# Kernel tuning notes

Measured on AMD Instinct MI355X. Metric: run time of the kernel, lower is better.

## Reference

```python
"""Hybrid decoder layer (Griffin-style gated parallel merge of three token mixers + squared-ReLU MLP).

Inputs:  x (BATCH, SEQ, D_MODEL) float32 residual stream, mem (BATCH, MEM_LEN, D_MODEL) float32 memory tokens,
         positions (BATCH, SEQ) int32 absolute token positions (used by rotary), plus per-layer parameters
         stacked along a leading DEPTH axis.
Output:  (BATCH, SEQ, D_MODEL) residual stream after DEPTH layers.

Per layer:
  h = RMSNorm(x)
  z = h @ W_in   (one combined projection; columns partitioned among: gMLP u|v, MLA q-latent | kv-latent | shared rope key,
                  memory cross-attention queries, and three per-channel branch gates)
  branch A: chunked causal gMLP spatial gating  u * (tril(W_s) v + b)  over 128-position chunks, 4 channel groups
  branch B: multi-head latent attention (low-rank q and kv, decoupled shared rotary key), QK-norm, causal
  branch C: cross-attention (4 heads) into RMSNorm(mem), QK-norm
  each branch -> its own projection to D_MODEL; merged = sum_b sigmoid(gate_b) * y_b ; x += merged @ W_out
  x += relu(RMSNorm(x) @ W1)^2 @ W2
"""
import math
import jax, jax.numpy as jnp
from jax import lax

D_MODEL = 1024
BATCH = 32
SEQ = 2048
DEPTH = 1

MEM_LEN = 256
MEM_HEADS = 4
MEM_HEAD_DIM = 128
GM_WIDTH = D_MODEL // 2
GM_CHUNK = 128
GM_GROUPS = 4
GM_GROUP_W = GM_WIDTH // GM_GROUPS
MLA_HEADS = 8
MLA_NOPE = 128
MLA_ROPE = 64
MLA_V = 128
Q_LORA = 384
KV_LORA = 256
ROPE_BASE = 10000.0
Q_BLOCK = 128
D_FF = 4 * D_MODEL
N_BRANCH = 3
EPS = 1e-6
W_GM = 2 * GM_WIDTH
W_MLA = Q_LORA + KV_LORA + MLA_ROPE
W_MEMQ = MEM_HEADS * MEM_HEAD_DIM
W_GATE = N_BRANCH * D_MODEL
W_IN_COLS = W_GM + W_MLA + W_MEMQ + W_GATE


def rmsnorm(x, g):
    xf = x.astype(jnp.float32)
    y = xf * lax.rsqrt(jnp.mean(xf * xf, axis=-1, keepdims=True) + EPS)
    return (y * g.astype(jnp.float32)).astype(x.dtype)


def layernorm(x, g, b):
    xf = x.astype(jnp.float32)
    mu = jnp.mean(xf, axis=-1, keepdims=True)
    xc = xf - mu
    y = xc * lax.rsqrt(jnp.mean(xc * xc, axis=-1, keepdims=True) + EPS)
    return (y * g.astype(jnp.float32) + b.astype(jnp.float32)).astype(x.dtype)


def rope_tables(positions):
    inv_freq = ROPE_BASE ** (-jnp.arange(0, MLA_ROPE, 2, dtype=jnp.float32) / MLA_ROPE)
    ang = positions.astype(jnp.float32)[..., None] * inv_freq
    return jnp.cos(ang), jnp.sin(ang)


def apply_rope(x, cos, sin):
    x1, x2 = jnp.split(x.astype(jnp.float32), 2, axis=-1)
    return jnp.concatenate([x1 * cos - x2 * sin, x2 * cos + x1 * sin], axis=-1).astype(x.dtype)


def gmlp_branch(z_u, z_v, g_ln, b_ln, w_s, b_s):
    B, S, _ = z_u.shape
    u = jax.nn.gelu(z_u)
    v = layernorm(jax.nn.gelu(z_v), g_ln, b_ln)
    v5 = v.reshape(B, S // GM_CHUNK, GM_CHUNK, GM_GROUPS, GM_GROUP_W)
    w_causal = jnp.tril(w_s).astype(v.dtype)
    mixed = jnp.einsum('gts,bnsgw->bntgw', w_causal, v5) + b_s.T[:, :, None].astype(v.dtype)
    return u * mixed.reshape(B, S, GM_WIDTH)


def mla_branch(c_q, c_kv, k_pe, cos, sin, g_cq, w_uq, g_ckv, w_ukv,
               g_q_nope, g_q_pe, g_k_nope, g_k_pe):
    B, S, _ = c_q.shape
    q = (rmsnorm(c_q, g_cq) @ w_uq).reshape(B, S, MLA_HEADS, MLA_NOPE + MLA_ROPE)
    q_nope, q_pe = q[..., :MLA_NOPE], q[..., MLA_NOPE:]
    kv = (rmsnorm(c_kv, g_ckv) @ w_ukv).reshape(B, S, MLA_HEADS, MLA_NOPE + MLA_V)
    k_nope, v = kv[..., :MLA_NOPE], kv[..., MLA_NOPE:]
    q_nope = rmsnorm(q_nope, g_q_nope)
    k_nope = rmsnorm(k_nope, g_k_nope)
    q_pe = apply_rope(rmsnorm(q_pe, g_q_pe), cos[:, :, None, :], sin[:, :, None, :])
    k_pe = apply_rope(rmsnorm(k_pe, g_k_pe), cos, sin)
    scale = 1.0 / math.sqrt(MLA_NOPE + MLA_ROPE)
    nb = S // Q_BLOCK
    qn_b = q_nope.reshape(B, nb, Q_BLOCK, MLA_HEADS, MLA_NOPE).transpose(1, 0, 2, 3, 4)
    qp_b = q_pe.reshape(B, nb, Q_BLOCK, MLA_HEADS, MLA_ROPE).transpose(1, 0, 2, 3, 4)
    key_pos = jnp.arange(S)

    def block(args):
        qn, qp, i = args
        s = (jnp.einsum('bqhd,bkhd->bhqk', qn, k_nope)
             + jnp.einsum('bqhd,bkd->bhqk', qp, k_pe)).astype(jnp.float32) * scale
        q_pos = i * Q_BLOCK + jnp.arange(Q_BLOCK)
        s = jnp.where((q_pos[:, None] >= key_pos[None, :])[None, None], s, -jnp.inf)
        p = jax.nn.softmax(s, axis=-1).astype(v.dtype)
        return jnp.einsum('bhqk,bkhd->bqhd', p, v)

    out = lax.map(block, (qn_b, qp_b, jnp.arange(nb)))
    return out.transpose(1, 0, 2, 3, 4).reshape(B, S, MLA_HEADS * MLA_V)


def memory_branch(q_m, mem, g_mem, w_mem_kv, g_mq, g_mk):
    B, S, _ = q_m.shape
    M = mem.shape[1]
    q = rmsnorm(q_m.reshape(B, S, MEM_HEADS, MEM_HEAD_DIM), g_mq)
    kv = (rmsnorm(mem, g_mem) @ w_mem_kv).reshape(B, M, 2, MEM_HEADS, MEM_HEAD_DIM)
    k = rmsnorm(kv[:, :, 0], g_mk)
    v = kv[:, :, 1]
    s = jnp.einsum('bshd,bmhd->bhsm', q, k).astype(jnp.float32) / math.sqrt(MEM_HEAD_DIM)
    p = jax.nn.softmax(s, axis=-1).astype(v.dtype)
    return jnp.einsum('bhsm,bmhd->bshd', p, v).reshape(B, S, MEM_HEADS * MEM_HEAD_DIM)


def setup_inputs(seed: int = 0) -> dict:
    key = jax.random.key(seed)
    ks = iter(jax.random.split(key, 40))

    def w(shape, fan_in):
        return jax.random.normal(next(ks), (DEPTH,) + shape, jnp.float32) * (fan_in ** -0.5)

    def gain(n):
        return 1.0 + 0.02 * jax.random.normal(next(ks), (DEPTH, n), jnp.float32)

    x = jax.random.normal(next(ks), (BATCH, SEQ, D_MODEL), jnp.float32)
    mem = jax.random.normal(next(ks), (BATCH, MEM_LEN, D_MODEL), jnp.float32)
    offset = jax.random.randint(next(ks), (BATCH, 1), 0, 4096, dtype=jnp.int32)
    positions = (offset + jnp.arange(SEQ, dtype=jnp.int32)[None, :]).astype(jnp.int32)
    return {
        "x": x,
        "mem": mem,
        "positions": positions,
        "g_mix": gain(D_MODEL),
        "w_in": w((D_MODEL, W_IN_COLS), D_MODEL),
        "g_cq": gain(Q_LORA),
        "w_uq": w((Q_LORA, MLA_HEADS * (MLA_NOPE + MLA_ROPE)), Q_LORA),
        "g_ckv": gain(KV_LORA),
        "w_ukv": w((KV_LORA, MLA_HEADS * (MLA_NOPE + MLA_V)), KV_LORA),
        "g_q_nope": gain(MLA_NOPE),
        "g_q_pe": gain(MLA_ROPE),
        "g_k_nope": gain(MLA_NOPE),
        "g_k_pe": gain(MLA_ROPE),
        "g_gm_ln": gain(GM_WIDTH),
        "b_gm_ln": 0.02 * jax.random.normal(next(ks), (DEPTH, GM_WIDTH), jnp.float32),
        "w_spatial": w((GM_GROUPS, GM_CHUNK, GM_CHUNK), GM_CHUNK),
        "b_spatial": 1.0 + 0.02 * jax.random.normal(next(ks), (DEPTH, GM_GROUPS, GM_CHUNK), jnp.float32),
        "g_mem": gain(D_MODEL),
        "w_mem_kv": w((D_MODEL, 2 * MEM_HEADS * MEM_HEAD_DIM), D_MODEL),
        "g_mq": gain(MEM_HEAD_DIM),
        "g_mk": gain(MEM_HEAD_DIM),
        "w_o_gm": w((GM_WIDTH, D_MODEL), GM_WIDTH),
        "w_o_mla": w((MLA_HEADS * MLA_V, D_MODEL), MLA_HEADS * MLA_V),
        "w_o_mem": w((MEM_HEADS * MEM_HEAD_DIM, D_MODEL), MEM_HEADS * MEM_HEAD_DIM),
        "w_out": w((D_MODEL, D_MODEL), D_MODEL),
        "g_ffn": gain(D_MODEL),
        "w_ff1": w((D_MODEL, D_FF), D_MODEL),
        "w_ff2": w((D_FF, D_MODEL), D_FF),
    }


def reference(x, mem, positions, g_mix, w_in, g_cq, w_uq, g_ckv, w_ukv,
              g_q_nope, g_q_pe, g_k_nope, g_k_pe, g_gm_ln, b_gm_ln, w_spatial, b_spatial,
              g_mem, w_mem_kv, g_mq, g_mk, w_o_gm, w_o_mla, w_o_mem, w_out,
              g_ffn, w_ff1, w_ff2):
    cos, sin = rope_tables(positions)
    split_at = [GM_WIDTH, W_GM, W_GM + Q_LORA, W_GM + Q_LORA + KV_LORA,
                W_GM + W_MLA, W_GM + W_MLA + W_MEMQ]
    for l in range(DEPTH):
        h = rmsnorm(x, g_mix[l])
        z = h @ w_in[l]
        z_u, z_v, c_q, c_kv, k_pe, q_m, z_g = jnp.split(z, split_at, axis=-1)
        y_gm = gmlp_branch(z_u, z_v, g_gm_ln[l], b_gm_ln[l], w_spatial[l], b_spatial[l]) @ w_o_gm[l]
        y_mla = mla_branch(c_q, c_kv, k_pe, cos, sin, g_cq[l], w_uq[l], g_ckv[l], w_ukv[l],
                           g_q_nope[l], g_q_pe[l], g_k_nope[l], g_k_pe[l]) @ w_o_mla[l]
        y_mem = memory_branch(q_m, mem, g_mem[l], w_mem_kv[l], g_mq[l], g_mk[l]) @ w_o_mem[l]
        gates = jax.nn.sigmoid(z_g).reshape(z_g.shape[:-1] + (N_BRANCH, D_MODEL))
        merged = gates[..., 0, :] * y_gm + gates[..., 1, :] * y_mla + gates[..., 2, :] * y_mem
        x = x + merged @ w_out[l]
        h2 = rmsnorm(x, g_ffn[l])
        x = x + jnp.square(jax.nn.relu(h2 @ w_ff1[l])) @ w_ff2[l]
    return x
```

## Files before the change

### kernel.hip

```cpp
#include <hip/hip_runtime.h>
#include <hip/hip_cooperative_groups.h>
#include <cstdio>
#include <cstdint>
namespace cg = cooperative_groups;
namespace pg8 {
#define PG8_LAS __attribute__((address_space(3)))
typedef unsigned short bf16_t;
typedef short bf16x8 __attribute__((ext_vector_type(8)));
typedef float f32x4 __attribute__((ext_vector_type(4)));
typedef unsigned u32x4 __attribute__((ext_vector_type(4)));
constexpr int BM = 256, BK = 64, HALF = 128, HTB = HALF * BK * 2  , STAGE_BYTES = 8 * HTB, NXCD = 8, WGM = 8;

__host__ __device__ __forceinline__ int lds_byte(int r, int c) { const int st = (r >> 4) * 2 + (c >> 5), rr = r & 15, cc = c & 31, ob = rr * 64 + cc * 2; return st * 1024 + (ob ^ (((ob >> 9) & 1) << 5)); }
__host__ __device__ __forceinline__ void stage_rc(int b, int& R, int& C) { const int st = b / 1024, sb = b % 1024, swz = sb ^ (((sb >> 9) & 1) << 5); R = (st >> 1) * 16 + swz / 64; C = (st & 1) * 32 + (swz % 64) / 2; }
__host__ __device__ __forceinline__ int perm32(int rho) { const int n = rho >> 4, i = rho & 15; return 8 * (i >> 2) + 4 * n + (i & 3); }

struct Unit { int pm, pn; };
struct Gemm { const bf16_t* A; const bf16_t* Bt; int M, N, K, lda; };

struct StaticOrder {
    int nM, nN, nwg, G, c;
    __host__ __device__ void init(int M, int N, int G_, int c_) { nM = M / BM; nN = N / BM; nwg = nM * nN; G = G_; c = c_; }
    __host__ __device__ bool next(int i, Unit& u) const {
        const long L = (long)i * G + c; if (L >= nwg) return false;
// ... 197 lines not shown
#pragma unroll
        for (int m = 0; m < 4; ++m)
#pragma unroll
            for (int bj = 0; bj < 2; ++bj) { if (bj < bj_lo) continue; float v[8]; ACC8(v, ai, bj, m, 1.0f); const float s = ssq8(v);
                if (fq == 0) P[(ai * 128 + m * 16 + rowl0) * 8 + bj * 4 + wc] = s; }
    EPI_BAR();
    float rs[8]; row_scales<NS>(rsp, rs_inv, grow0, rs);
    float g8[8];
    if (ROPE) { const int p0 = ch >> 1;
#pragma unroll
        for (int e = 0; e < 8; ++e) g8[e] = gain[(e & 1) * 32 + p0 + (e >> 1)] * oscale;
    } else { ld8f(gain + ch, g8);
#pragma unroll
        for (int e = 0; e < 8; ++e) g8[e] *= oscale; }
    f32x4 cs[4][2];
#define CS_LOAD(itn) do { const size_t gn_ = (size_t)(grow0 + ((itn) >> 2) * 128 + ((itn) & 3) * 16); cs[(itn) & 3][0] = *(const f32x4*)(rope + gn_ * 64 + ch); cs[(itn) & 3][1] = *(const f32x4*)(rope + gn_ * 64 + ch + 4); } while (0)
    if (ROPE) { CS_LOAD(0); CS_LOAD(1); CS_LOAD(2); CS_LOAD(3); }
#pragma unroll
    for (int it = 0; it < 8; ++it) { const int ai = it >> 2, m = it & 3, rl = ai * 128 + m * 16 + rowl0; const size_t grow = (size_t)(grow0 + ai * 128 + m * 16);
        __builtin_amdgcn_sched_barrier(0);
#pragma unroll
        for (int bj = 0; bj < 2; ++bj) { if (bj < bj_lo) continue;
            const f32x4 p4 = *(const LAS f32x4*)(P + rl * 8 + bj * 4);
            const float tot = ((GS == 128) ? (p4[0] + p4[1]) + (p4[2] + p4[3]) : (wc < 2 ? p4[0] + p4[1] : p4[2] + p4[3])) * rs[it] * rs[it];
            const float r = __builtin_amdgcn_rsqf(tot * (1.0f / GS) + EPSN) * rs[it];
            float v[8]; ACC8(v, ai, bj, m, r);
#pragma unroll
            for (int e = 0; e < 8; ++e) v[e] *= g8[e];
            if (ROPE) { const f32x4 c0 = cs[it & 3][0], c1 = cs[it & 3][1]; const float cv[8] = {c0[0], c0[1], c0[2], c0[3], c1[0], c1[1], c1[2], c1[3]};
#pragma unroll
                for (int k = 0; k < 4; ++k) { const float a = v[2 * k], b = v[2 * k + 1], c = cv[2 * k], sn = cv[2 * k + 1]; v[2 * k] = a * c - b * sn; v[2 * k + 1] = b * c + a * sn; } }
            st8(dst + grow * ld + bj * 128 + cl0, v); }
        __builtin_amdgcn_sched_barrier(0); if (ROPE && it + 4 < 8) CS_LOAD(it + 4); __builtin_amdgcn_sched_barrier(0); }
#undef CS_LOAD
}

enum { K_Z = 0, K_MEMKV, K_Q, K_KV, K_OUT, K_WOUT, K_FF1, K_FF2 };
template <int KIND> struct Epi {
    static constexpr bool PERM = true, AFTER_DRAIN = false;
    Bag b; int br;
    DI void operator()(const AccT& acc, const pg8::Unit& u, int wr, int wc, int fr_in, int fq_in) const {
        int ln_; asm volatile("v_mbcnt_lo_u32_b32 %0, -1, 0\n\tv_mbcnt_hi_u32_b32 %0, -1, %0" : "=v"(ln_));
        const int fr = ln_ & 15, fq = ln_ >> 4; (void)fr_in; (void)fq_in;
        const int grow0 = u.pm * 256 + wr * 64 + fr, cl0 = wc * 32 + 8 * fq, pn = u.pn, tc0 = pn * 256 + cl0;
#define IT_AI (it >> 2)
#define IT_M (it & 3)
#define IT_ROW ((size_t)(grow0 + (it >> 2) * 128 + (it & 3) * 16))
#define ITLOOP _Pragma("unroll") for (int it = 0; it < 8; ++it)
#define BJLOOP _Pragma("unroll") for (int bj = 0; bj < 2; ++bj)
#define SBE() __builtin_amdgcn_sched_barrier(0)
        if (KIND == K_Z) {
            float rs[8]; row_scales<0>(b.rstd_x, 0.f, grow0, rs);
            if (pn < 4) { bf16_t* dst = (pn < 2 ? b.zU : b.zV) + (pn & 1) * 256 + cl0;
                ITLOOP { BJLOOP { float v[8]; ACC8(v, IT_AI, bj, IT_M, rs[it]);
#pragma unroll
                    for (int e = 0; e < 8; ++e) v[e] = gelu_t(v[e]);
                    st8(dst + IT_ROW * 512 + bj * 128, v); } SBE(); }
            } else if (pn == 4 || pn == 6) { bf16_t* dst = (pn == 4 ? b.zCQ : b.zCKV) + cl0; const int ld = (pn == 4) ? 512 : 256; float* sq = (pn == 4) ? b.ssq_cq : b.ssq_ckv;
                ITLOOP { float s = 0.f; BJLOOP { float v[8]; ACC8(v, IT_AI, bj, IT_M, rs[it]); s += ssq8(v); st8(dst + IT_ROW * ld + bj * 128, v); } if (fq == 0) __hip_atomic_fetch_add(sq + IT_ROW, s, __ATOMIC_RELAXED, __HIP_MEMORY_SCOPE_AGENT); SBE(); }
            } else if (pn == 5) {
                ITLOOP { float v[8]; ACC8(v, IT_AI, 0, IT_M, rs[it]); const float s = ssq8(v); st8(b.zCQ + IT_ROW * 512 + 256 + cl0, v); if (fq == 0) __hip_atomic_fetch_add(b.ssq_cq + IT_ROW, s, __ATOMIC_RELAXED, __HIP_MEMORY_SCOPE_AGENT); SBE(); }
                headnorm<64, true, 0>(acc, b.rstd_x, 0.f, b.g_kp, 1.0f, b.zCQ + 256, 512, grow0, 1, wr, wc, fr, fq, b.P, b.rope);
            } else if (pn < 9) {
                headnorm<128, false, 0>(acc, b.rstd_x, 0.f, b.g_mq, LOG2E * 0.08838834764831845f, b.zQM + (pn - 7) * 256, 512, grow0, 0, wr, wc, fr, fq, b.P, nullptr);
            } else { bf16_t* dst = b.zG + (pn - 9) * 256 + cl0;
                ITLOOP { BJLOOP { float v[8]; ACC8(v, IT_AI, bj, IT_M, rs[it]);
#pragma unroll
                    for (int e = 0; e < 8; ++e) v[e] = sigm(v[e]);
                    st8(dst + IT_ROW * 3072 + bj * 128, v); } SBE(); }
            }
        }
        if (KIND == K_MEMKV) {
            if (pn < 2) headnorm<128, false, 0>(acc, b.rstd_mem, 0.f, b.g_mk, 1.0f, b.memkv + pn * 256, 1024, grow0, 0, wr, wc, fr, fq, b.P, nullptr);
            else { float rs[8]; row_scales<0>(b.rstd_mem, 0.f, grow0, rs); ITLOOP { BJLOOP { float v[8]; ACC8(v, IT_AI, bj, IT_M, rs[it]); st8(b.memkv + IT_ROW * 1024 + tc0 + bj * 128, v); } SBE(); } }
        }
        if (KIND == K_Q) {
            const float qs = LOG2E * 0.07216878364870323f;
            if (pn < 4) headnorm<128, false, 1>(acc, b.ssq_cq, 1.0f / 384.0f, b.g_qn, qs, b.q + pn * 256, 1536, grow0, 0, wr, wc, fr, fq, b.P, nullptr);
            else headnorm<64, true, 1>(acc, b.ssq_cq, 1.0f / 384.0f, b.g_qp, qs, b.q + pn * 256, 1536, grow0, 0, wr, wc, fr, fq, b.P, b.rope);
        }
        if (KIND == K_KV) {
            if (pn < 4) headnorm<128, false, 1>(acc, b.ssq_ckv, 1.0f / 256.0f, b.g_kn, 1.0f, b.kv + pn * 256, 2048, grow0, 0, wr, wc, fr, fq, b.P, nullptr);
            else { float rs[8]; row_scales<1>(b.ssq_ckv, 1.0f / 256.0f, grow0, rs); ITLOOP { BJLOOP { float v[8]; ACC8(v, IT_AI, bj, IT_M, rs[it]); st8(b.kv + IT_ROW * 2048 + tc0 + bj * 128, v); } SBE(); } }
        }
        if (KIND == K_OUT) {
            const int brn = br & 3; const bool accum = (br >> 8) != 0;
            u32x4 pg[4][2], pm[4][2];
#define OUT_LOAD(itn, buf) do { const size_t rw_ = (size_t)(grow0 + ((itn) >> 2) * 128 + ((itn) & 3) * 16); BJLOOP { pg[buf][bj] = *(const u32x4*)(b.zG + rw_ * 3072 + brn * 1024 + tc0 + bj * 128); \
                if (accum) pm[buf][bj] = *(const u32x4*)(b.merged + rw_ * 1024 + tc0 + bj * 128); } } while (0)
            OUT_LOAD(0, 0); OUT_LOAD(1, 1); OUT_LOAD(2, 2); OUT_LOAD(3, 3); SBE();
            ITLOOP {
                BJLOOP { const u32x4 gw = pg[it & 3][bj]; const float g[8] = {bflo(gw.x), bfhi(gw.x), bflo(gw.y), bfhi(gw.y), bflo(gw.z), bfhi(gw.z), bflo(gw.w), bfhi(gw.w)};
                    float v[8]; ACC8(v, IT_AI, bj, IT_M, 1.0f);
                    if (accum) { const u32x4 ow = pm[it & 3][bj]; const float o[8] = {bflo(ow.x), bfhi(ow.x), bflo(ow.y), bfhi(ow.y), bflo(ow.z), bfhi(ow.z), bflo(ow.w), bfhi(ow.w)};
#pragma unroll
                        for (int e = 0; e < 8; ++e) v[e] = o[e] + g[e] * v[e];
                    } else {
#pragma unroll
                        for (int e = 0; e < 8; ++e) v[e] = g[e] * v[e]; }
                    st8(b.merged + IT_ROW * 1024 + tc0 + bj * 128, v); }
                SBE(); if (it + 4 < 8) OUT_LOAD(it + 4, it & 3); SBE(); }
#undef OUT_LOAD
        }
        if (KIND == K_WOUT) {
            f32x4 px[4][2][2];
#define RES_LOAD(itn, buf) do { const float* p_ = b.x + (size_t)(grow0 + ((itn) >> 2) * 128 + ((itn) & 3) * 16) * 1024 + tc0; BJLOOP { px[buf][bj][0] = *(const f32x4*)(p_ + bj * 128); px[buf][bj][1] = *(const f32x4*)(p_ + bj * 128 + 4); } } while (0)
            RES_LOAD(0, 0); RES_LOAD(1, 1); RES_LOAD(2, 2); RES_LOAD(3, 3); SBE();
            ITLOOP {
                float s = 0.f;
                BJLOOP { float v[8]; ACC8(v, IT_AI, bj, IT_M, 1.0f); const f32x4 x0 = px[it & 3][bj][0], x1v = px[it & 3][bj][1];
                    v[0] += x0[0]; v[1] += x0[1]; v[2] += x0[2]; v[3] += x0[3]; v[4] += x1v[0]; v[5] += x1v[1]; v[6] += x1v[2]; v[7] += x1v[3];
#pragma unroll
                    for (int e = 0; e < 8; ++e) s += v[e] * v[e];
                    st8(b.x1b + IT_ROW * 1024 + tc0 + bj * 128, v); }
                s = xsum16(s); s = xsum32(s); if (fq == 0) __hip_atomic_fetch_add(b.ssq2 + IT_ROW, s, __ATOMIC_RELAXED, __HIP_MEMORY_SCOPE_AGENT);
                SBE(); if (it + 4 < 8) RES_LOAD(it + 4, it & 3); SBE(); }
#undef RES_LOAD
        }
        if (KIND == K_FF2) {
            u32x4 px[4][2];
#define RES_LOAD(itn, buf) do { const bf16_t* p_ = b.x1b + (size_t)(grow0 + ((itn) >> 2) * 128 + ((itn) & 3) * 16) * 1024 + tc0; BJLOOP { px[buf][bj] = *(const u32x4*)(p_ + bj * 128); } } while (0)
            RES_LOAD(0, 0); RES_LOAD(1, 1); RES_LOAD(2, 2); RES_LOAD(3, 3); SBE();
            ITLOOP {
                BJLOOP { float v[8]; ACC8(v, IT_AI, bj, IT_M, 1.0f); const u32x4 w = px[it & 3][bj];
                    float* op = b.out + IT_ROW * 1024 + tc0 + bj * 128;
                    *(f32x4*)op = (f32x4){v[0] + bflo(w.x), v[1] + bfhi(w.x), v[2] + bflo(w.y), v[3] + bfhi(w.y)}; *(f32x4*)(op + 4) = (f32x4){v[4] + bflo(w.z), v[5] + bfhi(w.z), v[6] + bflo(w.w), v[7] + bfhi(w.w)}; }
                SBE(); if (it + 4 < 8) RES_LOAD(it + 4, it & 3); SBE(); }
#undef RES_LOAD
        }
        if (KIND == K_FF1) {
            float rs[8]; row_scales<1>(b.ssq2, 1.0f / 1024.0f, grow0, rs);
            ITLOOP { BJLOOP { float v[8]; ACC8(v, IT_AI, bj, IT_M, rs[it]);
#pragma unroll
                for (int e = 0; e < 8; ++e) { const float t = fmaxf(v[e], 0.f); v[e] = t * t; }
                st8(b.hdn + IT_ROW * 4096 + tc0 + bj * 128, v); } SBE(); }
        }
#undef IT_AI
#undef IT_M
#undef IT_ROW
#undef ITLOOP
#undef BJLOOP
#undef SBE
    }
};

DI int crow(int r, int hi) { return (r & 3) + 8 * (r >> 2) + 4 * hi; }
DI s16x4 vtr(const LAS char* p) { return __builtin_bit_cast(s16x4, __builtin_amdgcn_ds_read_tr16_b64_v4i16((LAS v4i16_t*)p)); }
#define MFMA32(a, b, c) __builtin_amdgcn_mfma_f32_32x32x16_bf16((a), (b), (c), 0, 0, 0)
DI bf16x8 pack8(const f32x16& x, int o) { u32x4 w; w.x = cvtpk(x[o], x[o + 1]); w.y = cvtpk(x[o + 2], x[o + 3]); w.z = cvtpk(x[o + 4], x[o + 5]); w.w = cvtpk(x[o + 6], x[o + 7]); return __builtin_bit_cast(bf16x8, w); }

template <int DQK, bool CAUSAL, int ABL = 0>
DI void attn_unit(LAS char* lds, const bf16_t* Qa, int pQa, const bf16_t* Qb, int pQb, const bf16_t* Ka, int pKa, const bf16_t* Kb, int pKb,
                  const bf16_t* V, int pV, bf16_t* O, int pO, int q0, int NT) {
    constexpr int KP = DQK * 2 + 16, VP = 320, KBUF = 64 * KP, VBUF = 64 * VP, SLOT = KBUF + VBUF, NDS = DQK / 16, KB = (DQK == 192) ? 3 : 4, NKB = NDS / KB;
    constexpr int KC16 = KP / 16, NKC = KBUF / 1024, NVC = VBUF / 1024, NCH = NKC + NVC, NOPS = (NCH + 7) / 8;
    static_assert(KBUF % 1024 == 0 && VBUF % 1024 == 0 && 3 * SLOT <= P_OFF + 8192 && (NOPS == 5 || NOPS == 6), "attention ring geometry");
    int tid_ = threadIdx.x; asm volatile("" : "+v"(tid_));
    const int tid = tid_, lane = tid & 63, wid = __builtin_amdgcn_readfirstlane(tid >> 6), r = lane & 31, h = lane >> 5;
    const size_t qrow = (size_t)(q0 + 32 * wid + r);
    asm volatile("s_waitcnt lgkmcnt(0)\n\ts_barrier" ::: "memory");
    const char* gp[NOPS]; unsigned ginc[NOPS]; int loff[NOPS];
#pragma unroll
    for (int j = 0; j < NOPS; ++j) { const int c = (wid + 8 * j < NCH) ? wid + 8 * j : NCH - 1; loff[j] = c * 1024;
        if (c < NKC) { const int idx = 64 * c + lane, row = idx / KC16, cb = idx - row * KC16;
            if (DQK == 192 && cb >= 16 && cb < 24) { gp[j] = (const char*)(Kb + (size_t)row * pKb + (cb - 16) * 8); ginc[j] = 64u * (unsigned)pKb * 2u; }
            else { gp[j] = (const char*)(Ka + (size_t)row * pKa + (cb < 16 ? cb * 8 : 0)); ginc[j] = 64u * (unsigned)pKa * 2u; }
        } else { const int idx = 64 * (c - NKC) + lane, row = idx / 20, cb = idx - row * 20;
            gp[j] = (const char*)(V + (size_t)row * pV + (cb < 16 ? cb * 8 : 0)); ginc[j] = 64u * (unsigned)pV * 2u; } }
#define AT_ISSUE(slot) do { if (ABL & 8) break; _Pragma("unroll") for (int j = 0; j < NOPS; ++j) { \
        __builtin_amdgcn_global_load_lds((const unsigned*)gp[j], (LAS unsigned*)(lds + (slot) * SLOT + loff[j]), 16, 0, 0); gp[j] += ginc[j]; } } while (0)
#define AT_WAITBAR(n) asm volatile("s_waitcnt vmcnt(" #n ") lgkmcnt(0)\n\ts_barrier" ::: "memory")
#define AT_WAIT_NEWEST() do { if (NOPS == 6) AT_WAITBAR(6); else AT_WAITBAR(5); } while (0)
#define SB() __builtin_amdgcn_sched_barrier(0)
#define LDK(dst, bi) do { _Pragma("unroll") for (int j = 0; j < KB; ++j) { dst[2 * j] = *(const LAS bf16x8*)(kb_ + ((bi) * KB + j) * 32); dst[2 * j + 1] = *(const LAS bf16x8*)(kb_ + 32 * KP + ((bi) * KB + j) * 32); } } while (0)
#define MMK(src, bi) do { if (ABL & 1) { _Pragma("unroll") for (int j = 0; j < KB; ++j) { s0[j] += (float)src[2 * j][0]; s1[j] += (float)src[2 * j + 1][0]; } break; } _Pragma("unroll") for (int j = 0; j < KB; ++j) { s0 = MFMA32(src[2 * j], qf[(bi) * KB + j], s0); s1 = MFMA32(src[2 * j + 1], qf[(bi) * KB + j], s1); } } while (0)
#define TRR(dst, off) asm volatile("ds_read_b64_tr_b16 %0, %1 offset:%c2" : "=&v"(dst) : "v"(va_), "i"(off) : "memory")
#define LDV(lo, hi, s) do { _Pragma("unroll") for (int d = 0; d < 4; ++d) { TRR(lo[d], (16 * (s)) * VP + d * 64); TRR(hi[d], (16 * (s) + 8) * VP + d * 64); } } while (0)
#define MMV(lo, hi, s) do { if (ABL & 4) { _Pragma("unroll") for (int d = 0; d < 4; ++d) o[d][0] += (float)lo[d][0] + (float)hi[d][0] + (float)pf[s][d]; break; } _Pragma("unroll") for (int d = 0; d < 4; ++d) o[d] = MFMA32(((bf16x8){lo[d][0], lo[d][1], lo[d][2], lo[d][3], hi[d][0], hi[d][1], hi[d][2], hi[d][3]}), pf[s], o[d]); } while (0)
#define LGKM(n) asm volatile("s_waitcnt lgkmcnt(" #n ")" ::: "memory")
    AT_ISSUE(0);
    if (NT > 1) AT_ISSUE(1);
    bf16x8 qf[NDS];
#pragma unroll
    for (int ds = 0; ds < 8; ++ds) qf[ds] = *(const bf16x8*)(Qa + qrow * pQa + 16 * ds + 8 * h);
    if (DQK == 192) {
#pragma unroll
        for (int ds = 8; ds < NDS; ++ds) qf[ds] = *(const bf16x8*)(Qb + qrow * pQb + 16 * (ds - 8) + 8 * h); }
    AT_WAITBAR(0);
    float mrow = -INFINITY, lsum = 0.f;
    f32x16 o[4];
#pragma unroll
    for (int d = 0; d < 4; ++d)
#pragma unroll
        for (int i = 0; i < 16; ++i) o[d][i] = 0.f;
    const int qmin = q0 + 32 * wid, qpos = qmin + r;
    const int q4 = (lane & 15) >> 2, p4 = lane & 3, blk = (lane >> 4) & 1;
    int sc = 0, sn2 = 2;
#pragma unroll 1
    for (int t = 0; t < NT; ++t) {
        if (t + 2 < NT) AT_ISSUE(sn2);
        const bool active = !CAUSAL || (64 * t <= qmin + 31);
        if (active) {
            const LAS char* kb_ = lds + sc * SLOT + r * KP + 16 * h; const LAS char* vb_ = lds + sc * SLOT + KBUF + (4 * h + q4) * VP + blk * 32 + p4 * 8;
            f32x16 s0, s1;
#pragma unroll
            for (int i = 0; i < 16; ++i) { s0[i] = 0.f; s1[i] = 0.f; }
            bf16x8 fa[2 * KB], fb[2 * KB];
            SB(); LDK(fa, 0); SB();
#pragma unroll
            for (int bi = 0; bi < NKB; ++bi) {
                if (bi & 1) { if (bi + 1 < NKB) LDK(fa, bi + 1); SB(); MMK(fb, bi); SB(); }
                else { if (bi + 1 < NKB) LDK(fb, bi + 1); SB(); MMK(fa, bi); SB(); } }
            if (CAUSAL && (64 * t + 63 > qmin)) {
#pragma unroll
                for (int i = 0; i < 16; ++i) { const int kv = 64 * t + crow(i, h); if (kv > qpos) s0[i] = -INFINITY; if (kv + 32 > qpos) s1[i] = -INFINITY; } }
            float a_ = fmaxf(fmaxf(s0[0], s0[1]), s1[0]), b_ = fmaxf(fmaxf(s0[2], s0[3]), s1[1]); a_ = fmaxf(fmaxf(a_, s1[2]), s1[3]);
#pragma unroll
            for (int i = 4; i < 16; i += 4) { a_ = fmaxf(fmaxf(a_, s0[i]), s0[i + 1]); b_ = fmaxf(fmaxf(b_, s0[i + 2]), s0[i + 3]); a_ = fmaxf(fmaxf(a_, s1[i]), s1[i + 1]); b_ = fmaxf(fmaxf(b_, s1[i + 2]), s1[i + 3]); }
            const float mx = xmax32(fmaxf(a_, b_));
            const float mn = fmaxf(mrow, mx), alpha = __builtin_amdgcn_exp2f(mrow - mn); mrow = mn;
            const unsigned va_ = (unsigned)(size_t)vb_;
            s16x4 la[4], ha[4], lb[4], hb[4];
            SB(); LDV(la, ha, 0); SB();
            float ps = 0.f;
#pragma unroll
            for (int i = 0; i < 16; ++i) { if (!(ABL & 2)) { s0[i] = __builtin_amdgcn_exp2f(s0[i] - mn); s1[i] = __builtin_amdgcn_exp2f(s1[i] - mn); } ps += s0[i] + s1[i]; }
            lsum = lsum * alpha + ps;
            if (__any(alpha != 1.0f)) {
#pragma unroll
                for (int d = 0; d < 4; ++d)
#pragma unroll
                    for (int i = 0; i < 16; ++i) o[d][i] *= alpha; }
            bf16x8 pf[4]; pf[0] = pack8(s0, 0); pf[1] = pack8(s0, 8); pf[2] = pack8(s1, 0); pf[3] = pack8(s1, 8);
            SB(); LDV(lb, hb, 1); LGKM(8); SB(); MMV(la, ha, 0); SB();
            LDV(la, ha, 2); LGKM(8); SB(); MMV(lb, hb, 1); SB();
            LDV(lb, hb, 3); LGKM(8); SB(); MMV(la, ha, 2); SB();
            LGKM(0); SB(); MMV(lb, hb, 3); SB();
        }
        if (t + 1 < NT) { if (t + 2 < NT) AT_WAIT_NEWEST(); else AT_WAITBAR(0); }
        sn2 = sc; sc = (sc == 2) ? 0 : sc + 1;
    }
    lsum = xsum32(lsum);
    const float inv = 1.0f / lsum;
    bf16_t* orow = O + qrow * pO + 4 * h;
#pragma unroll
    for (int d = 0; d < 4; ++d)
#pragma unroll
        for (int g = 0; g < 4; ++g) { u32x2 w; w.x = cvtpk(o[d][4 * g] * inv, o[d][4 * g + 1] * inv); w.y = cvtpk(o[d][4 * g + 2] * inv, o[d][4 * g + 3] * inv); *(u32x2*)(orow + 32 * d + 8 * g) = w; }
#undef AT_ISSUE
#undef AT_WAITBAR
#undef AT_WAIT_NEWEST
#undef SB
#undef LDK
#undef MMK
#undef LDV
#undef MMV
#undef TRR
#undef LGKM
}

DI void gmlp_unit(LAS char* lds, bf16_t* zU, const bf16_t* zV, const float* g_ln, const float* b_ln, const bf16_t* Wb, const float* b_sp, int R0, bool dummy = false) {
    constexpr int WP = 272, VP = 320;
    int tid_ = threadIdx.x; asm volatile("" : "+v"(tid_));
    const int tid = tid_, lane = tid & 63, wid = __builtin_amdgcn_readfirstlane(tid >> 6), r = lane & 31, h = lane >> 5;
    LAS char* Wl = lds; LAS char* Vn = lds + 128 * WP; LAS float* St = (LAS float*)(lds + 128 * WP + 128 * VP);
    __syncthreads();
    { u32x4 rw[16];
#pragma unroll
      for (int i = 0; i < 16; ++i) rw[i] = *(const u32x4*)(zV + (size_t)(R0 + wid * 16 + i) * 512 + lane * 8);
#pragma unroll
      for (int i = 0; i < 16; ++i) { const int s = wid * 16 + i; const u32x4 w = rw[i];
        const float v[8] = {bflo(w.x), bfhi(w.x), bflo(w.y), bfhi(w.y), bflo(w.z), bfhi(w.z), bflo(w.w), bfhi(w.w)};
        float a = 0.f, q = 0.f;
#pragma unroll
        for (int e = 0; e < 8; ++e) { a += v[e]; q += v[e] * v[e]; }
        a = wave_sum(a); q = wave_sum(q);
        const float mu = a * (1.0f / 512.0f), var = fmaxf(q * (1.0f / 512.0f) - mu * mu, 0.f);
        if (lane == 0) { St[2 * s] = mu; St[2 * s + 1] = __builtin_amdgcn_rsqf(var + EPSN); } } }
    const int q4 = (lane & 15) >> 2, p4 = lane & 3, blk = (lane >> 4) & 1, cb = wid & 3, tp = wid >> 2;
    const int lt = tid >> 4, lc8 = (tid & 15) * 8;
    u32x4 pw[4], pv[4]; f32x4 pg[2], pb[2];
#define GM_FETCH(g) do { _Pragma("unroll") for (int i = 0; i < 4; ++i) { pw[i] = *(const u32x4*)(Wb + (size_t)(g) * 16384 + (lt + 32 * i) * 128 + lc8); pv[i] = *(const u32x4*)(zV + (size_t)(R0 + lt + 32 * i) * 512 + (g) * 128 + lc8); } \
        pg[0] = *(const f32x4*)(g_ln + (g) * 128 + lc8); pg[1] = *(const f32x4*)(g_ln + (g) * 128 + lc8 + 4); pb[0] = *(const f32x4*)(b_ln + (g) * 128 + lc8); pb[1] = *(const f32x4*)(b_ln + (g) * 128 + lc8 + 4); } while (0)
    GM_FETCH(0);
#pragma unroll 1
    for (int g = 0; g < 4; ++g) {
        __syncthreads();
#pragma unroll
        for (int i = 0; i < 4; ++i) { const int s = lt + 32 * i;
            *(LAS u32x4*)(Wl + s * WP + lc8 * 2) = pw[i];
            const u32x4 w = pv[i]; float v[8] = {bflo(w.x), bfhi(w.x), bflo(w.y), bfhi(w.y), bflo(w.z), bfhi(w.z), bflo(w.w), bfhi(w.w)};
            const float mu = St[2 * s], rsd = St[2 * s + 1];
#pragma unroll
            for (int e = 0; e < 8; ++e) v[e] = (v[e] - mu) * rsd * pg[e >> 2][e & 3] + pb[e >> 2][e & 3];
            u32x4 o; o.x = cvtpk(v[0], v[1]); o.y = cvtpk(v[2], v[3]); o.z = cvtpk(v[4], v[5]); o.w = cvtpk(v[6], v[7]); *(LAS u32x4*)(Vn + s * VP + lc8 * 2) = o; }
        __syncthreads();
        if (g + 1 < 4) GM_FETCH(g + 1);
        u32x2 uw[2][4]; float bs[2];
#pragma unroll
        for (int tb = 0; tb < 2; ++tb) { const int t = 32 * (2 * tp + tb) + r; bs[tb] = b_sp[g * 128 + t]; const bf16_t* up = zU + (size_t)(R0 + t) * 512 + g * 128 + 32 * cb + 4 * h;
#pragma unroll
            for (int k = 0; k < 4; ++k) uw[tb][k] = *(const u32x2*)(up + 8 * k); }
        f32x16 a0, a1;
#pragma unroll
        for (int i = 0; i < 16; ++i) { a0[i] = 0.f; a1[i] = 0.f; }
        const int tb0 = 2 * tp, tb1 = 2 * tp + 1;
        const LAS char* vb_ = Vn + (8 * h + q4) * VP + cb * 64 + blk * 32 + p4 * 8;
        bf16x8 af[8], b0f[8], b1f[8];
#pragma unroll
        for (int ss = 0; ss < 8; ++ss) {
            if (16 * ss <= 32 * tb1 + 31) {
                const s16x4 lo = vtr(vb_ + (16 * ss) * VP), hi = vtr(vb_ + (16 * ss + 4) * VP);
                af[ss] = (bf16x8){lo[0], lo[1], lo[2], lo[3], hi[0], hi[1], hi[2], hi[3]};
                b1f[ss] = *(const LAS bf16x8*)(Wl + (32 * tb1 + r) * WP + (16 * ss + 8 * h) * 2);
                if (16 * ss <= 32 * tb0 + 31) b0f[ss] = *(const LAS bf16x8*)(Wl + (32 * tb0 + r) * WP + (16 * ss + 8 * h) * 2); } }
        __builtin_amdgcn_sched_barrier(0);
#pragma unroll
        for (int ss = 0; ss < 8; ++ss) {
            if (16 * ss <= 32 * tb1 + 31) { a1 = MFMA32(af[ss], b1f[ss], a1); if (16 * ss <= 32 * tb0 + 31) a0 = MFMA32(af[ss], b0f[ss], a0); } }
#pragma unroll
        for (int tb = 0; tb < 2; ++tb) { const int t = 32 * (2 * tp + tb) + r; bf16_t* up = zU + (size_t)(R0 + t) * 512 + g * 128 + 32 * cb + 4 * h;
#pragma unroll
            for (int k = 0; k < 4; ++k) { const u32x2 u2 = uw[tb][k]; u32x2 w; const f32x16& a = tb ? a1 : a0; const float b_ = bs[tb];
                w.x = cvtpk(bflo(u2.x) * (a[4 * k] + b_), bfhi(u2.x) * (a[4 * k + 1] + b_)); w.y = cvtpk(bflo(u2.y) * (a[4 * k + 2] + b_), bfhi(u2.y) * (a[4 * k + 3] + b_));
                if (dummy) w = u2;
                *(u32x2*)(up + 8 * k) = w; } }
    }
#undef GM_FETCH
}

DI int srccol(int mat, int n) {
    if (mat == 0) { if (n < 1408) return n; if (n < 1472) { const int c = n - 1408; return 1664 + (c & 1) * 32 + (c >> 1); } if (n < 1536) return -1; if (n < 1792) return 1408 + (n - 1536); return n - 64; }
    if (mat == 1) { if (n < 1024) return (n >> 7) * 192 + (n & 127); const int c = n - 1024, hh = c >> 6, cc = c & 63; return hh * 192 + 128 + (cc & 1) * 32 + (cc >> 1); }
    if (mat == 2) { if (n < 1024) return (n >> 7) * 256 + (n & 127); const int c = n - 1024; return (c >> 7) * 256 + 128 + (c & 127); }
    return n;
}
DI void transpose_item(const float* W, const float* gain, int K, int Ns, int Nd, int mat, bf16_t* WT, LAS float* scr, int item, int lane) {
    const int nblk = Nd / 32, kb = item / nblk, nb = item % nblk, k0 = 64 * kb, n0 = 32 * nb;
    const int sc = srccol(mat, n0 + (lane & 31));
#pragma unroll 8
    for (int i = 0; i < 32; ++i) { const int kk = 2 * i + (lane >> 5); float v = 0.f; if (sc >= 0) v = W[(size_t)(k0 + kk) * Ns + sc]; if (gain) v *= gain[k0 + kk]; scr[kk * 33 + (lane & 31)] = v; }
    asm volatile("s_waitcnt lgkmcnt(0)" ::: "memory");
    const int c = lane & 7;
#pragma unroll
    for (int j = 0; j < 4; ++j) { const int n = (lane >> 3) + 8 * j; const LAS float* s = scr + (8 * c) * 33 + n;
        u32x4 o; o.x = cvtpk(s[0 * 33], s[1 * 33]); o.y = cvtpk(s[2 * 33], s[3 * 33]); o.z = cvtpk(s[4 * 33], s[5 * 33]); o.w = cvtpk(s[6 * 33], s[7 * 33]);
        *(u32x4*)(WT + (size_t)(n0 + n) * K + k0 + 8 * c) = o; }
    asm volatile("s_waitcnt lgkmcnt(0)" ::: "memory");
}
template <int NR> DI void rows_to_bf16(const float* x0, bf16_t* o0, float* rstd0, int rstride, int nvalid, int lane) {
    f32x4 v[NR][4];
#pragma unroll
    for (int r = 0; r < NR; ++r) { const f32x4* xr = (const f32x4*)(x0 + (size_t)(r < nvalid ? r : 0) * rstride * 1024) + lane;
#pragma unroll
        for (int j = 0; j < 4; ++j) v[r][j] = xr[64 * j]; }
#pragma unroll
    for (int r = 0; r < NR; ++r) { if (r >= nvalid) break; float s = 0.f;
#pragma unroll
        for (int j = 0; j < 4; ++j) s += (v[r][j][0] * v[r][j][0] + v[r][j][1] * v[r][j][1]) + (v[r][j][2] * v[r][j][2] + v[r][j][3] * v[r][j][3]);
        s = wave_sum(s);
        u32x2* o8 = (u32x2*)(o0 + (size_t)r * rstride * 1024) + lane;
#pragma unroll
        for (int j = 0; j < 4; ++j) { u32x2 w; w.x = cvtpk(v[r][j][0], v[r][j][1]); w.y = cvtpk(v[r][j][2], v[r][j][3]); o8[64 * j] = w; }
        if (lane == 0) rstd0[(size_t)r * rstride] = __builtin_amdgcn_rsqf(s * (1.0f / 1024.0f) + EPSN); }
}


#define RLX_AGENT __ATOMIC_RELAXED, __HIP_MEMORY_SCOPE_AGENT
#define XB_TMO      128
#define XB_XCNT(j)  (256  + 64 * (j))
#define XB_XSUB(j)  (1280 + 64 * (j))
#define XB_XGEN(j)  (2304 + 64 * (j))
#define XB_TOP      3328
#define XB_TOPGEN   3392
#define XCD_BAR_WORDS 3456
#define XB_SPIN_CAP (1u << 18)

__device__ __forceinline__ unsigned xb_ld(unsigned* p)              { return __hip_atomic_load(p, __ATOMIC_RELAXED, __HIP_MEMORY_SCOPE_AGENT); }
__device__ __forceinline__ unsigned xb_add(unsigned* p, unsigned v) { return __hip_atomic_fetch_add(p, v, __ATOMIC_RELAXED, __HIP_MEMORY_SCOPE_AGENT); }
__device__ __forceinline__ unsigned xb_xcc_id() { return (unsigned)__builtin_amdgcn_s_getreg((3 << 11) | 20) & 0xFu; }
#define XB_SPIN(cond, bar) do { unsigned _sp = 0; while (cond) { __builtin_amdgcn_s_sleep(1); \
    if ((++_sp & 255u) == 0u) { if (xb_ld(&(bar)[XB_TMO])) break; if (_sp > XB_SPIN_CAP) { atomicAdd(&(bar)[XB_TMO], 1u); break; } } } } while (0)

struct XcdBarrier {
    unsigned* bar; unsigned x;
    volatile LAS unsigned* st;
};

__device__ __forceinline__ XcdBarrier xcd_barrier_post(unsigned* bar, volatile LAS unsigned* st) {
    XcdBarrier b; b.bar = bar; b.x = xb_xcc_id(); b.st = st;
    if (threadIdx.x == 0) (void)xb_add(&bar[XB_XCNT(b.x)], 1u);
    return b;
}
__device__ __forceinline__ void xcd_barrier_complete(unsigned* bar, unsigned x, unsigned& nloc, unsigned& nx) {
    const unsigned G = gridDim.x * gridDim.y * gridDim.z;
    unsigned sum, cnt, mine, sp = 0u;
    for (;;) {
        sum = 0u; cnt = 0u; mine = 0u;
#pragma unroll
        for (unsigned j = 0; j < 16; ++j) { const unsigned c = xb_ld(&bar[XB_XCNT(j)]); sum += c; cnt += (c > 0u) ? 1u : 0u; mine = (j == x) ? c : mine; }
        if (sum == G) break;
// ... 242 lines not shown
```

Baseline: 3.252 ms.

## Use lazy softmax rescaling with max folded into QK MFMA accumulator init

Replaces the online-softmax running max with a lazily updated offset. It is only raised when some row's tile max exceeds a threshold, and -mhat is used as the initial accumulator of the first QK MFMA, so the subtraction comes for free. This removes the per-tile alpha exp and the O rescale in the common case. It also changes the K-fragment batching for DQK=192 and rewrites the output store to use permlane32_swap for 16-byte stores. In exchange, exp arguments can reach up to the threshold, which risks reduced precision or overflow headroom in bf16 P.

```diff
diff --git a/kernel.hip b/kernel.hip
--- a/kernel.hip
+++ b/kernel.hip
@@ -373,7 +373,8 @@
 template <int DQK, bool CAUSAL, int ABL = 0>
 DI void attn_unit(LAS char* lds, const bf16_t* Qa, int pQa, const bf16_t* Qb, int pQb, const bf16_t* Ka, int pKa, const bf16_t* Kb, int pKb,
                   const bf16_t* V, int pV, bf16_t* O, int pO, int q0, int NT) {
-    constexpr int KP = DQK * 2 + 16, VP = 320, KBUF = 64 * KP, VBUF = 64 * VP, SLOT = KBUF + VBUF, NDS = DQK / 16, KB = (DQK == 192) ? 3 : 4, NKB = NDS / KB;
+    constexpr int KP = DQK * 2 + 16, VP = 320, KBUF = 64 * KP, VBUF = 64 * VP, SLOT = KBUF + VBUF, NDS = DQK / 16, KB = (DQK == 192) ? 2 : 4, NKB = NDS / KB;
+    constexpr float THR = 8.0f;
     constexpr int KC16 = KP / 16, NKC = KBUF / 1024, NVC = VBUF / 1024, NCH = NKC + NVC, NOPS = (NCH + 7) / 8;
     static_assert(KBUF % 1024 == 0 && VBUF % 1024 == 0 && 3 * SLOT <= P_OFF + 8192 && (NOPS == 5 || NOPS == 6), "attention ring geometry");
     int tid_ = threadIdx.x; asm volatile("" : "+v"(tid_));
@@ -394,7 +395,9 @@
 #define AT_WAIT_NEWEST() do { if (NOPS == 6) AT_WAITBAR(6); else AT_WAITBAR(5); } while (0)
 #define SB() __builtin_amdgcn_sched_barrier(0)
 #define LDK(dst, bi) do { _Pragma("unroll") for (int j = 0; j < KB; ++j) { dst[2 * j] = *(const LAS bf16x8*)(kb_ + ((bi) * KB + j) * 32); dst[2 * j + 1] = *(const LAS bf16x8*)(kb_ + 32 * KP + ((bi) * KB + j) * 32); } } while (0)
-#define MMK(src, bi) do { if (ABL & 1) { _Pragma("unroll") for (int j = 0; j < KB; ++j) { s0[j] += (float)src[2 * j][0]; s1[j] += (float)src[2 * j + 1][0]; } break; } _Pragma("unroll") for (int j = 0; j < KB; ++j) { s0 = MFMA32(src[2 * j], qf[(bi) * KB + j], s0); s1 = MFMA32(src[2 * j + 1], qf[(bi) * KB + j], s1); } } while (0)
+#define MMK(src, bi) do { _Pragma("unroll") for (int j = 0; j < KB; ++j) { \
+        if ((bi) == 0 && j == 0) { s0 = MFMA32(src[0], qf[0], negm); s1 = MFMA32(src[1], qf[0], negm); } \
+        else { s0 = MFMA32(src[2 * j], qf[(bi) * KB + j], s0); s1 = MFMA32(src[2 * j + 1], qf[(bi) * KB + j], s1); } } } while (0)
 #define TRR(dst, off) asm volatile("ds_read_b64_tr_b16 %0, %1 offset:%c2" : "=&v"(dst) : "v"(va_), "i"(off) : "memory")
 #define LDV(lo, hi, s) do { _Pragma("unroll") for (int d = 0; d < 4; ++d) { TRR(lo[d], (16 * (s)) * VP + d * 64); TRR(hi[d], (16 * (s) + 8) * VP + d * 64); } } while (0)
 #define MMV(lo, hi, s) do { if (ABL & 4) { _Pragma("unroll") for (int d = 0; d < 4; ++d) o[d][0] += (float)lo[d][0] + (float)hi[d][0] + (float)pf[s][d]; break; } _Pragma("unroll") for (int d = 0; d < 4; ++d) o[d] = MFMA32(((bf16x8){lo[d][0], lo[d][1], lo[d][2], lo[d][3], hi[d][0], hi[d][1], hi[d][2], hi[d][3]}), pf[s], o[d]); } while (0)
@@ -408,7 +411,10 @@
 #pragma unroll
         for (int ds = 8; ds < NDS; ++ds) qf[ds] = *(const bf16x8*)(Qb + qrow * pQb + 16 * (ds - 8) + 8 * h); }
     AT_WAITBAR(0);
-    float mrow = -INFINITY, lsum = 0.f;
+    float mhat = 0.f, lsum = 0.f;
+    f32x16 negm;
+#pragma unroll
+    for (int i = 0; i < 16; ++i) negm[i] = 0.f;
     f32x16 o[4];
 #pragma unroll
     for (int d = 0; d < 4; ++d)
@@ -424,8 +430,6 @@
         if (active) {
             const LAS char* kb_ = lds + sc * SLOT + r * KP + 16 * h; const LAS char* vb_ = lds + sc * SLOT + KBUF + (4 * h + q4) * VP + blk * 32 + p4 * 8;
             f32x16 s0, s1;
-#pragma unroll
-            for (int i = 0; i < 16; ++i) { s0[i] = 0.f; s1[i] = 0.f; }
             bf16x8 fa[2 * KB], fb[2 * KB];
             SB(); LDK(fa, 0); SB();
 #pragma unroll
@@ -438,20 +442,24 @@
             float a_ = fmaxf(fmaxf(s0[0], s0[1]), s1[0]), b_ = fmaxf(fmaxf(s0[2], s0[3]), s1[1]); a_ = fmaxf(fmaxf(a_, s1[2]), s1[3]);
 #pragma unroll
             for (int i = 4; i < 16; i += 4) { a_ = fmaxf(fmaxf(a_, s0[i]), s0[i + 1]); b_ = fmaxf(fmaxf(b_, s0[i + 2]), s0[i + 3]); a_ = fmaxf(fmaxf(a_, s1[i]), s1[i + 1]); b_ = fmaxf(fmaxf(b_, s1[i + 2]), s1[i + 3]); }
-            const float mx = xmax32(fmaxf(a_, b_));
-            const float mn = fmaxf(mrow, mx), alpha = __builtin_amdgcn_exp2f(mrow - mn); mrow = mn;
+            const float rm = xmax32(fmaxf(a_, b_));
             const unsigned va_ = (unsigned)(size_t)vb_;
             s16x4 la[4], ha[4], lb[4], hb[4];
             SB(); LDV(la, ha, 0); SB();
+            if (t == 0 || __any(rm > THR)) {
+                const float dl = (t == 0) ? rm : fmaxf(rm, 0.f), fsc = __builtin_amdgcn_exp2f(-dl);
+                mhat += dl; lsum *= fsc;
+#pragma unroll
+                for (int i = 0; i < 16; ++i) { s0[i] -= dl; s1[i] -= dl; negm[i] = -mhat; }
+                if (t != 0) {
+#pragma unroll
+                    for (int d = 0; d < 4; ++d)
+#pragma unroll
+                        for (int i = 0; i < 16; ++i) o[d][i] *= fsc; } }
             float ps = 0.f;
 #pragma unroll
-            for (int i = 0; i < 16; ++i) { if (!(ABL & 2)) { s0[i] = __builtin_amdgcn_exp2f(s0[i] - mn); s1[i] = __builtin_amdgcn_exp2f(s1[i] - mn); } ps += s0[i] + s1[i]; }
-            lsum = lsum * alpha + ps;
-            if (__any(alpha != 1.0f)) {
-#pragma unroll
-                for (int d = 0; d < 4; ++d)
-#pragma unroll
-                    for (int i = 0; i < 16; ++i) o[d][i] *= alpha; }
+            for (int i = 0; i < 16; ++i) { s0[i] = __builtin_amdgcn_exp2f(s0[i]); s1[i] = __builtin_amdgcn_exp2f(s1[i]); ps += s0[i] + s1[i]; }
+            lsum += ps;
             bf16x8 pf[4]; pf[0] = pack8(s0, 0); pf[1] = pack8(s0, 8); pf[2] = pack8(s1, 0); pf[3] = pack8(s1, 8);
             SB(); LDV(lb, hb, 1); LGKM(8); SB(); MMV(la, ha, 0); SB();
             LDV(la, ha, 2); LGKM(8); SB(); MMV(lb, hb, 1); SB();
@@ -463,11 +471,15 @@
     }
     lsum = xsum32(lsum);
     const float inv = 1.0f / lsum;
-    bf16_t* orow = O + qrow * pO + 4 * h;
+    bf16_t* orow = O + qrow * pO + 8 * h;
 #pragma unroll
     for (int d = 0; d < 4; ++d)
 #pragma unroll
-        for (int g = 0; g < 4; ++g) { u32x2 w; w.x = cvtpk(o[d][4 * g] * inv, o[d][4 * g + 1] * inv); w.y = cvtpk(o[d][4 * g + 2] * inv, o[d][4 * g + 3] * inv); *(u32x2*)(orow + 32 * d + 8 * g) = w; }
+        for (int gp = 0; gp < 2; ++gp) { const int g = 2 * gp;
+            const unsigned ax = cvtpk(o[d][4 * g] * inv, o[d][4 * g + 1] * inv), ay = cvtpk(o[d][4 * g + 2] * inv, o[d][4 * g + 3] * inv);
+            const unsigned bx = cvtpk(o[d][4 * g + 4] * inv, o[d][4 * g + 5] * inv), by = cvtpk(o[d][4 * g + 6] * inv, o[d][4 * g + 7] * inv);
+            const auto rx = __builtin_amdgcn_permlane32_swap(ax, bx, false, false); const auto ry = __builtin_amdgcn_permlane32_swap(ay, by, false, false);
+            *(u32x4*)(orow + 32 * d + 16 * gp) = (u32x4){rx[0], ry[0], rx[1], ry[1]}; }
 #undef AT_ISSUE
 #undef AT_WAITBAR
 #undef AT_WAIT_NEWEST
```

Measured after the change: 3.186 ms. -2.0%, faster.
